# Kernel optimization log

Measured on AMD Instinct MI355X. Metric: run time of the kernel, lower is better.

## Reference

```python
import math
import jax, jax.numpy as jnp
from jax import lax
import numpy as np

D_MODEL = 1024
BATCH = 8
SEQ = 2048
DEPTH = 1
DEC_BATCH = 128
DEC_SEQ = 8
PAST_LEN = 16384

D_INNER = 2 * D_MODEL
HEAD_DIM = 64
N_HEADS = D_INNER // HEAD_DIM
N_GROUPS = 8
HEADS_PER_GROUP = N_HEADS // N_GROUPS
D_STATE = 128
CONV_W = 4
CONV_DIM = D_INNER + 2 * N_GROUPS * D_STATE
CHUNK = 128
POOL_DIM = D_MODEL
POOL_WINDOWS = (2, 4, 8, 16)
N_POOL_GROUPS = len(POOL_WINDOWS)
POOL_GC = POOL_DIM // N_POOL_GROUPS
POOL_BUF = max(POOL_WINDOWS) - 1
N_BRANCH = 2
IN_DIM = D_INNER + CONV_DIM + N_HEADS + POOL_DIM + N_BRANCH * D_MODEL
D_FF = 2816
PLE_DIM = 256
EPS = 1e-6


def _rmsnorm(x, g):
    xf = x.astype(jnp.float32)
    y = xf * lax.rsqrt(jnp.mean(xf * xf, axis=-1, keepdims=True) + EPS)
    return (y * g.astype(jnp.float32)).astype(x.dtype)


def _swiglu(u, w_gu, w_down):
    gate, up = jnp.split(u @ w_gu, 2, axis=-1)
    return (jax.nn.silu(gate) * up) @ w_down


def _ssd(x, dt, A, Bm, Cm, h0):
    b, l = x.shape[:2]
    q = min(CHUNK, l)
    nc = -(-l // q)
    pad = nc * q - l
    if pad:
        padw = lambda a: jnp.pad(a, [(0, 0), (0, pad)] + [(0, 0)] * (a.ndim - 2))
        x, dt, Bm, Cm = padw(x), padw(dt), padw(Bm), padw(Cm)
    rs = lambda a: a.reshape((b, nc, q) + a.shape[2:])
    x, dt, Bm, Cm = rs(x), rs(dt), rs(Bm), rs(Cm)
    a_cs = jnp.cumsum(dt * A, axis=2)
    causal = jnp.tril(jnp.ones((q, q), dtype=bool))
    diff = a_cs[:, :, :, None] - a_cs[:, :, None, :]
    decay = jnp.exp(jnp.where(causal[:, :, None, None], diff, -jnp.inf))
    cb = jnp.einsum('bcqgn,bcsgn->bcqsg', Cm, Bm).astype(jnp.float32)
    w_in = cb[..., None] * decay * dt[:, :, None]
    y_diag = jnp.einsum('bcqsgr,bcsgrp->bcqgrp', w_in, x)
    decay_s = jnp.exp(a_cs[:, :, -1:] - a_cs)
    xw = (decay_s * dt)[..., None] * x
    st = jnp.einsum('bcsgn,bcsgrp->bcgrpn', Bm, xw).astype(jnp.float32)
    chunk_decay = jnp.exp(a_cs[:, :, -1])

    def step(h, inp):
        d, s = inp
        return d[..., None, None] * h + s, h

    h_last, h_prev = lax.scan(step, h0.astype(jnp.float32),
                              (jnp.moveaxis(chunk_decay, 1, 0), jnp.moveaxis(st, 1, 0)))
    y_off = jnp.einsum('bcqgn,cbgrpn->bcqgrp', Cm, h_prev) * jnp.exp(a_cs)[..., None]
    y = (y_diag + y_off).reshape((b, nc * q) + x.shape[3:])[:, :l]
    return y, h_last


def _pool(v, prev, pos0):
    l = v.shape[1]
    ext = jnp.concatenate([prev.astype(v.dtype), v], axis=1)
    cs = jnp.cumsum(ext.astype(jnp.float32), axis=1)
    cs = jnp.pad(cs, [(0, 0), (1, 0), (0, 0)])
    t = jnp.arange(l)
    outs = []
    for gi, w in enumerate(POOL_WINDOWS):
        sl = slice(gi * POOL_GC, (gi + 1) * POOL_GC)
        s = cs[:, POOL_BUF + 1:POOL_BUF + 1 + l, sl] - cs[:, POOL_BUF + 1 - w:POOL_BUF + 1 - w + l, sl]
        cnt = jnp.minimum(pos0 + t + 1, w).astype(jnp.float32)
        outs.append(s / cnt[None, :, None])
    mean = jnp.concatenate(outs, axis=-1)
    return (mean - v.astype(jnp.float32)).astype(v.dtype), ext[:, -POOL_BUF:]


def _layer(x, p, ssm0, conv0, pool0, pos0,
           norm_ffn1, w_ffn1_gu, w_ffn1_down, norm_mix, w_in, conv_w, conv_b,
           dt_bias, a_log, d_skip, norm_ssd, w_ssd_out, w_pool_group, pool_scale,
           w_pool_out, w_o, norm_ffn2, w_ffn2_gu, w_ffn2_down, norm_ple, w_ple_gate, w_ple):
    b, l, _ = x.shape
    h = x + 0.5 * _swiglu(_rmsnorm(x, norm_ffn1), w_ffn1_gu, w_ffn1_down)
    u = _rmsnorm(h, norm_mix)
    proj = u @ w_in
    cuts = np.cumsum([D_INNER, CONV_DIM, N_HEADS, POOL_DIM]).tolist()
    z, xbc, dt_raw, v, gates = jnp.split(proj, cuts, axis=-1)
    ext = jnp.concatenate([conv0.astype(xbc.dtype), xbc], axis=1)
    conv = conv_b + sum(ext[:, k:k + l] * conv_w[k] for k in range(CONV_W))
    new_conv = ext[:, -(CONV_W - 1):]
    xbc = jax.nn.silu(conv)
    xs, Bm, Cm = jnp.split(xbc, [D_INNER, D_INNER + N_GROUPS * D_STATE], axis=-1)
    xs = xs.reshape(b, l, N_GROUPS, HEADS_PER_GROUP, HEAD_DIM)
    Bm = Bm.reshape(b, l, N_GROUPS, D_STATE)
    Cm = Cm.reshape(b, l, N_GROUPS, D_STATE)
    dt = jax.nn.softplus(dt_raw.astype(jnp.float32) + dt_bias.astype(jnp.float32))
    dt = dt.reshape(b, l, N_GROUPS, HEADS_PER_GROUP)
    A = -jnp.exp(a_log.astype(jnp.float32)).reshape(N_GROUPS, HEADS_PER_GROUP)
    h0 = ssm0.reshape(b, N_GROUPS, HEADS_PER_GROUP, HEAD_DIM, D_STATE)
    y, h_last = _ssd(xs, dt, A, Bm, Cm, h0)
    y = y + d_skip.reshape(N_GROUPS, HEADS_PER_GROUP)[..., None] * xs
    y = y.reshape(b, l, D_INNER).astype(x.dtype) * jax.nn.silu(z)
    y = _rmsnorm(y.reshape(b, l, N_GROUPS, D_INNER // N_GROUPS),
                 norm_ssd.reshape(N_GROUPS, D_INNER // N_GROUPS)).reshape(b, l, D_INNER)
    a_branch = y @ w_ssd_out
    pooled, new_pool = _pool(v, pool0, pos0)
    pooled = jnp.einsum('blgc,gcd->blgd', pooled.reshape(b, l, N_POOL_GROUPS, POOL_GC), w_pool_group)
    b_branch = (pooled.reshape(b, l, POOL_DIM) * pool_scale) @ w_pool_out
    g = jax.nn.sigmoid(gates.astype(jnp.float32)).reshape(b, l, N_BRANCH, D_MODEL).astype(x.dtype)
    h = h + (g[:, :, 0] * a_branch + g[:, :, 1] * b_branch) @ w_o
    h = h + 0.5 * _swiglu(_rmsnorm(h, norm_ffn2), w_ffn2_gu, w_ffn2_down)
    pg = jax.nn.sigmoid((_rmsnorm(h, norm_ple) @ w_ple_gate).astype(jnp.float32)).astype(x.dtype)
    h = h + pg * (p @ w_ple)
    new_ssm = h_last.reshape(b, N_HEADS, HEAD_DIM, D_STATE).astype(ssm0.dtype)
    return h, new_ssm, new_conv, new_pool


def setup_inputs(seed: int = 0) -> dict:
    key = jax.random.key(seed)
    ks = iter(jax.random.split(key, 48))
    f32 = jnp.float32
    nrm = lambda shape, s: jax.random.normal(next(ks), shape, f32) * s
    gain = lambda shape: 1.0 + nrm(shape, 0.02)
    d = {}
    d['x_prompt'] = nrm((BATCH, SEQ, D_MODEL), 1.0)
    d['x_sample'] = nrm((DEC_BATCH, DEC_SEQ, D_MODEL), 1.0)
    d['state_ssm'] = nrm((DEPTH, DEC_BATCH, N_HEADS, HEAD_DIM, D_STATE), 0.1)
    d['state_conv'] = nrm((DEPTH, DEC_BATCH, CONV_W - 1, CONV_DIM), 1.0)
    d['state_pool'] = nrm((DEPTH, DEC_BATCH, POOL_BUF, POOL_DIM), 1.0)
    d['p_prompt'] = nrm((DEPTH, BATCH, SEQ, PLE_DIM), 1.0)
    d['p_sample'] = nrm((DEPTH, DEC_BATCH, DEC_SEQ, PLE_DIM), 1.0)
    d['norm_ffn1'] = gain((DEPTH, D_MODEL))
    d['w_ffn1_gu'] = nrm((DEPTH, D_MODEL, 2 * D_FF), D_MODEL ** -0.5)
    d['w_ffn1_down'] = nrm((DEPTH, D_FF, D_MODEL), D_FF ** -0.5)
    d['norm_mix'] = gain((DEPTH, D_MODEL))
    d['w_in'] = nrm((DEPTH, D_MODEL, IN_DIM), D_MODEL ** -0.5)
    d['conv_w'] = nrm((DEPTH, CONV_W, CONV_DIM), CONV_W ** -0.5)
    d['conv_b'] = nrm((DEPTH, CONV_DIM), 0.01)
    dt0 = jnp.exp(jax.random.uniform(next(ks), (DEPTH, N_HEADS), f32,
                                     minval=math.log(1e-3), maxval=math.log(1e-1)))
    d['dt_bias'] = dt0 + jnp.log(-jnp.expm1(-dt0))
    d['a_log'] = jnp.log(jax.random.uniform(next(ks), (DEPTH, N_HEADS), f32, minval=1.0, maxval=16.0))
    d['d_skip'] = gain((DEPTH, N_HEADS))
    d['norm_ssd'] = gain((DEPTH, D_INNER))
    d['w_ssd_out'] = nrm((DEPTH, D_INNER, D_MODEL), D_INNER ** -0.5)
    d['w_pool_group'] = nrm((DEPTH, N_POOL_GROUPS, POOL_GC, POOL_GC), POOL_GC ** -0.5)
    d['pool_scale'] = gain((DEPTH, POOL_DIM))
    d['w_pool_out'] = nrm((DEPTH, POOL_DIM, D_MODEL), POOL_DIM ** -0.5)
    d['w_o'] = nrm((DEPTH, D_MODEL, D_MODEL), D_MODEL ** -0.5)
    d['norm_ffn2'] = gain((DEPTH, D_MODEL))
    d['w_ffn2_gu'] = nrm((DEPTH, D_MODEL, 2 * D_FF), D_MODEL ** -0.5)
    d['w_ffn2_down'] = nrm((DEPTH, D_FF, D_MODEL), D_FF ** -0.5)
    d['norm_ple'] = gain((DEPTH, D_MODEL))
    d['w_ple_gate'] = nrm((DEPTH, D_MODEL, D_MODEL), D_MODEL ** -0.5)
    d['w_ple'] = nrm((DEPTH, PLE_DIM, D_MODEL), PLE_DIM ** -0.5)
    d['norm_final'] = gain((D_MODEL,))
    return d


def reference(x_prompt, x_sample, state_ssm, state_conv, state_pool, p_prompt, p_sample,
              norm_ffn1, w_ffn1_gu, w_ffn1_down, norm_mix, w_in, conv_w, conv_b,
              dt_bias, a_log, d_skip, norm_ssd, w_ssd_out, w_pool_group, pool_scale,
              w_pool_out, w_o, norm_ffn2, w_ffn2_gu, w_ffn2_down, norm_ple, w_ple_gate,
              w_ple, norm_final):
    hp, hs = x_prompt, x_sample
    ssm_p, conv_p, pool_p, ssm_s, conv_s, pool_s = [], [], [], [], [], []
    for i in range(DEPTH):
        w = (norm_ffn1[i], w_ffn1_gu[i], w_ffn1_down[i], norm_mix[i], w_in[i], conv_w[i], conv_b[i],
             dt_bias[i], a_log[i], d_skip[i], norm_ssd[i], w_ssd_out[i], w_pool_group[i],
             pool_scale[i], w_pool_out[i], w_o[i], norm_ffn2[i], w_ffn2_gu[i], w_ffn2_down[i],
             norm_ple[i], w_ple_gate[i], w_ple[i])
        z_ssm = jnp.zeros((BATCH, N_HEADS, HEAD_DIM, D_STATE), state_ssm.dtype)
        z_conv = jnp.zeros((BATCH, CONV_W - 1, CONV_DIM), hp.dtype)
        z_pool = jnp.zeros((BATCH, POOL_BUF, POOL_DIM), hp.dtype)
        hp, s1, c1, q1 = _layer(hp, p_prompt[i], z_ssm, z_conv, z_pool, 0, *w)
        hs, s2, c2, q2 = _layer(hs, p_sample[i], state_ssm[i], state_conv[i], state_pool[i], PAST_LEN, *w)
        ssm_p.append(s1); conv_p.append(c1); pool_p.append(q1)
        ssm_s.append(s2); conv_s.append(c2); pool_s.append(q2)
    y_prompt = _rmsnorm(hp, norm_final)
    y_sample = _rmsnorm(hs, norm_final)
    return (y_prompt, y_sample, jnp.stack(ssm_p), jnp.stack(conv_p), jnp.stack(pool_p),
            jnp.stack(ssm_s), jnp.stack(conv_s), jnp.stack(pool_s))
```

## Files before the change

kernel.hip:

```cpp
#include <hip/hip_runtime.h>
#include <cstdio>
#include <cstdint>

#define REP_MASK 0x0
#ifndef MK_MULTI_LAUNCH
#define MK_MULTI_LAUNCH 0
#endif

#define GAS __attribute__((address_space(1)))
#define LAS __attribute__((address_space(3)))
typedef unsigned short bf16_t;
typedef short bf16x8 __attribute__((ext_vector_type(8)));
typedef float f32x4 __attribute__((ext_vector_type(4)));
typedef float f32x2 __attribute__((ext_vector_type(2)));
typedef unsigned u32x4 __attribute__((ext_vector_type(4)));
typedef unsigned u32x2 __attribute__((ext_vector_type(2)));
typedef GAS unsigned gu32;

constexpr int DM = 1024, BATCH = 8, SEQ = 2048, DECB = 128, DECS = 8;
constexpr int MP = BATCH * SEQ, MS = DECB * DECS, M = MP + MS;
constexpr int DI = 2048, HD = 64, NH = 32, NG = 8, HPG = 4, DSTATE = 128, CD = 4096;
constexpr int PD = 1024, PBUF = 15, DFF = 2816, PLE = 256;
constexpr int IN_DIM = 9248, NIN = 9472;
constexpr float EPS = 1e-6f;
// ... 30 lines not shown
__device__ __forceinline__ float bf2f(unsigned b) { return __builtin_bit_cast(float, b << 16); }
__device__ __forceinline__ float bflo(unsigned w) { return __builtin_bit_cast(float, w << 16); }
__device__ __forceinline__ float bfhi(unsigned w) { return __builtin_bit_cast(float, w & 0xffff0000u); }
typedef __bf16 bf16x2_t __attribute__((ext_vector_type(2)));
__device__ __forceinline__ unsigned cvt_pk_bf16(float lo, float hi) { const bf16x2_t v = {(__bf16)lo, (__bf16)hi}; return __builtin_bit_cast(unsigned, v); }
__device__ __forceinline__ float sigm_f(float x) { return __builtin_amdgcn_rcpf(1.0f + __expf(-x)); }
__device__ __forceinline__ float silu_f(float x) { return x * __builtin_amdgcn_rcpf(1.0f + __expf(-x)); }
__device__ __forceinline__ float wave_sum(float v) {
#pragma unroll
    for (int o = 1; o < 64; o <<= 1) v += __shfl_xor(v, o);
    return v;
}

struct Frame {
    LAS unsigned char* lds;
    volatile LAS unsigned* MISC;
    gu32* ctl;
    int tid, lane, wave, vcu, G;
    unsigned char* ws;
    float* out;
    const float* in[30];
};
enum { I_XP = 0, I_XS, I_SSM, I_CONV, I_POOL, I_PP, I_PS, I_NFFN1, I_WGU1, I_WD1, I_NMIX, I_WIN, I_CONVW, I_CONVB, I_DTB, I_ALOG, I_DSKIP, I_NSSD, I_WSSO, I_WPGRP, I_PSCALE,
       I_WPOUT, I_WO, I_NFFN2, I_WGU2, I_WD2, I_NPLE, I_WPG, I_WPLE, I_NFINAL };

namespace pg8 {
constexpr int BM = 256, BK = 64, HALF = 128, HTB = HALF * BK * 2, STAGE_BYTES = 8 * HTB, NXCD = 8, WGM = 4;
__host__ __device__ __forceinline__ int lds_byte(int r, int c) { const int st = (r >> 4) * 2 + (c >> 5), rr = r & 15, cc = c & 31, ob = rr * 64 + cc * 2; return st * 1024 + (ob ^ (((ob >> 9) & 1) << 5)); }
__host__ __device__ __forceinline__ void stage_rc(int b, int& R, int& C) { const int st = b / 1024, sb = b % 1024, swz = sb ^ (((sb >> 9) & 1) << 5); R = (st >> 1) * 16 + swz / 64; C = (st & 1) * 32 + (swz % 64) / 2; }
__host__ __device__ __forceinline__ int perm32(int rho) { const int n = rho >> 4, i = rho & 15; return 8 * (i >> 2) + 4 * n + (i & 3); }
struct Unit { int pm, pn; };
struct Gemm { const bf16_t* A; const bf16_t* Bt; int M, N, K; int lda; int a_pn_step; };
struct StaticOrder {
    int nM, nN, nwg, G, c;
    __host__ __device__ void init(int M_, int N_, int G_, int c_) { nM = M_ / BM; nN = N_ / BM; nwg = nM * nN; G = G_; c = c_; }
    __host__ __device__ void init_tail(int M_, int N_, int G_, int c_) { init(M_, N_, G_, (G_ - 1) - c_); }
    __host__ __device__ bool next(int i, Unit& u) const {
        const long L = (long)i * G + c; if (L >= nwg) return false;
        int wgid = (int)L; { const int q = nwg / NXCD, r = nwg % NXCD, xcd = wgid % NXCD, off = wgid / NXCD; wgid = (xcd < r ? xcd * (q + 1) : r * (q + 1) + (xcd - r) * q) + off; }
        const int nig = WGM * nN, gid = wgid / nig, fm = gid * WGM, gsz = (nM - fm) < WGM ? (nM - fm) : WGM;
        u.pm = fm + ((wgid % nig) % gsz); u.pn = (wgid % nig) / gsz; return true;
    }
};

enum EpiKind { EK_GU = 1, EK_RES = 2, EK_WIN = 3, EK_T1 = 4, EK_MERGE = 5, EK_BF16 = 6, EK_PLE = 7 };
struct Epi {
    const float* stats_in;
    float* stats_out;
    bf16_t* obf;
    float* of32;
    const float* res_p; const float* res_s;
    const bf16_t* res_bf;
    const bf16_t* gates;
    const bf16_t* q;
    bf16_t *Z, *XBC, *V, *GATES, *HALO; float* DT; const float* dt_bias; float *conv_p, *conv_s, *pool_p, *pool_s;
    int kind; int ldo; float coef; int pad;
};

__device__ __forceinline__ u32x4 pack8(const f32x4 a, const f32x4 b) { u32x4 w; w.x = cvt_pk_bf16(a[0], a[1]); w.y = cvt_pk_bf16(a[2], a[3]); w.z = cvt_pk_bf16(b[0], b[1]); w.w = cvt_pk_bf16(b[2], b[3]); return w; }
__device__ __forceinline__ void unpack8(const u32x4 w, f32x4& a, f32x4& b) { a = (f32x4){bflo(w.x), bfhi(w.x), bflo(w.y), bfhi(w.y)}; b = (f32x4){bflo(w.z), bfhi(w.z), bflo(w.w), bfhi(w.w)}; }

__device__ __forceinline__ float row_rs(const float* stats, int row) {
    if (!stats) return 1.0f;
    const GAS f32x4* sp = (const GAS f32x4*)(stats + (size_t)row * 16);
    const f32x4 a = sp[0], b = sp[1], c = sp[2], d = sp[3]; const f32x4 s = (a + b) + (c + d);
    return __builtin_amdgcn_rsqf(((s[0] + s[1]) + (s[2] + s[3])) * (1.0f / 1024.0f) + EPS);
}
__device__ __forceinline__ float softplus_f(float x) { const float e = __expf(-fabsf(x)); const float l = (e < 0.01f) ? e * (1.0f - e * (0.5f - e * (1.0f / 3.0f))) : __logf(1.0f + e); return fmaxf(x, 0.f) + l; }

__device__ __forceinline__ void epilogue(const Epi& E, const f32x4 (&acc)[2][2][4][2], const Unit& u, int wr, int wc, int fr, int fq) {
    const int rowb = u.pm * BM + wr * 64 + fr;
// ... 459 lines not shown
            const unsigned og = xb_add(&bar[XB_TOP], 1u);
            const unsigned tg = og / nx;
            if (og + 1u == (tg + 1u) * nx) xb_add(&bar[XB_TOPGEN], 1u);
            else XB_SPIN(xb_ld(&bar[XB_TOPGEN]) == tg, bar);
            __builtin_amdgcn_fence(__ATOMIC_ACQUIRE, "agent");
            xb_add(&bar[XB_XGEN(b.x)], 1u);
            asm volatile("s_waitcnt vmcnt(0)" ::: "memory");
        } else {
            XB_SPIN(xb_ld(&bar[XB_XGEN(b.x)]) == gen, bar);
            __builtin_amdgcn_fence(__ATOMIC_ACQUIRE, "agent");
            asm volatile("s_waitcnt vmcnt(0)" ::: "memory");
        }
    }
    __syncthreads();
}

__device__ __forceinline__ void p0_transpose_item(const float* W, int K, int N, const float* gain, bf16_t* WT, int k0, int n0, int drow0, LAS float* scr, int lane) {
#pragma unroll
    for (int i = 0; i < 8; ++i) { const int kk = 8 * i + (lane >> 3), nn = 4 * (lane & 7);
        f32x4 v = *(const GAS f32x4*)(W + (size_t)(k0 + kk) * N + n0 + nn);
        if (gain) v = v * *(const GAS float*)(gain + k0 + kk);
        scr[kk * 33 + nn] = v.x; scr[kk * 33 + nn + 1] = v.y; scr[kk * 33 + nn + 2] = v.z; scr[kk * 33 + nn + 3] = v.w; }
    LDS_WAIT(); asm volatile("" ::: "memory");
    const int c = lane & 7;
#pragma unroll
    for (int j = 0; j < 4; ++j) { const int n = (lane >> 3) + 8 * j; const LAS float* s = scr + (8 * c) * 33 + n;
        u32x4 o; o.x = pk2(s[0 * 33], s[1 * 33]); o.y = pk2(s[2 * 33], s[3 * 33]); o.z = pk2(s[4 * 33], s[5 * 33]); o.w = pk2(s[6 * 33], s[7 * 33]);
        *(GAS u32x4*)(WT + (size_t)(drow0 + n) * K + k0 + 8 * c) = o; }
    LDS_WAIT(); asm volatile("" ::: "memory");
}
__device__ __forceinline__ int map_gu(int n0) { return n0 < DFF ? (n0 / 128) * 256 + (n0 % 128) : ((n0 - DFF) / 128) * 256 + 128 + ((n0 - DFF) % 128); }
__device__ __forceinline__ int map_win(int n0) { return n0 < 6144 ? n0 : (n0 < 6176 ? 9216 + (n0 - 6144) : n0 - 32); }

__device__ __forceinline__ void p0_prologue(Frame& F) {
    LAS float* scr = (LAS float*)(F.lds + F.wave * 16384);
    const int gw = F.vcu * NWAVES + F.wave, NGW = F.G * NWAVES, lane = F.lane;
    bf16_t* const wgu1 = (bf16_t*)(F.ws + WS_WGU1); bf16_t* const wd1 = (bf16_t*)(F.ws + WS_WD1); bf16_t* const win = (bf16_t*)(F.ws + WS_WIN);
    bf16_t* const wsso = (bf16_t*)(F.ws + WS_WSSO); bf16_t* const wo = (bf16_t*)(F.ws + WS_WO); bf16_t* const wgu2 = (bf16_t*)(F.ws + WS_WGU2);
    bf16_t* const wd2 = (bf16_t*)(F.ws + WS_WD2); bf16_t* const wpg = (bf16_t*)(F.ws + WS_WPG); bf16_t* const wple = (bf16_t*)(F.ws + WS_WPLE);
    constexpr int I_GU = (DM / 64) * (2 * DFF / 32), I_D = (DFF / 64) * (DM / 32), I_IN = (DM / 64) * (IN_DIM / 32), I_SSO = (DI / 64) * (DM / 32), I_SQ = (DM / 64) * (DM / 32), I_PLE = (PLE / 64) * (DM / 32);
    constexpr int NITEMS = 2 * I_GU + 2 * I_D + I_IN + I_SSO + 3 * I_SQ + I_PLE;
    bf16_t* const wpot = (bf16_t*)(F.ws + WS_WPOT);
    for (int it = gw; it < NITEMS; it += NGW) {
        int r = it;
        if (r < I_GU) { const int nb = 2 * DFF / 32, kb = r / nb, n0 = (r % nb) * 32; p0_transpose_item(F.in[I_WGU1], DM, 2 * DFF, F.in[I_NFFN1], wgu1, kb * 64, n0, map_gu(n0), scr, lane); continue; } r -= I_GU;
        if (r < I_GU) { const int nb = 2 * DFF / 32, kb = r / nb, n0 = (r % nb) * 32; p0_transpose_item(F.in[I_WGU2], DM, 2 * DFF, F.in[I_NFFN2], wgu2, kb * 64, n0, map_gu(n0), scr, lane); continue; } r -= I_GU;
        if (r < I_D) { const int nb = DM / 32, kb = r / nb, n0 = (r % nb) * 32; p0_transpose_item(F.in[I_WD1], DFF, DM, nullptr, wd1, kb * 64, n0, n0, scr, lane); continue; } r -= I_D;
        if (r < I_D) { const int nb = DM / 32, kb = r / nb, n0 = (r % nb) * 32; p0_transpose_item(F.in[I_WD2], DFF, DM, nullptr, wd2, kb * 64, n0, n0, scr, lane); continue; } r -= I_D;
        if (r < I_IN) { const int nb = IN_DIM / 32, kb = r / nb, n0 = (r % nb) * 32; p0_transpose_item(F.in[I_WIN], DM, IN_DIM, F.in[I_NMIX], win, kb * 64, n0, map_win(n0), scr, lane); continue; } r -= I_IN;
        if (r < I_SSO) { const int nb = DM / 32, kb = r / nb, n0 = (r % nb) * 32; p0_transpose_item(F.in[I_WSSO], DI, DM, F.in[I_NSSD], wsso, kb * 64, n0, n0, scr, lane); continue; } r -= I_SSO;
        if (r < I_SQ) { const int nb = DM / 32, kb = r / nb, n0 = (r % nb) * 32; p0_transpose_item(F.in[I_WO], DM, DM, nullptr, wo, kb * 64, n0, n0, scr, lane); continue; } r -= I_SQ;
        if (r < I_SQ) { const int nb = DM / 32, kb = r / nb, n0 = (r % nb) * 32; p0_transpose_item(F.in[I_WPG], DM, DM, F.in[I_NPLE], wpg, kb * 64, n0, n0, scr, lane); continue; } r -= I_SQ;
        if (r < I_SQ) { const int nb = DM / 32, kb = r / nb, n0 = (r % nb) * 32; p0_transpose_item(F.in[I_WPOUT], PD, DM, F.in[I_PSCALE], wpot, kb * 64, n0, n0, scr, lane); continue; } r -= I_SQ;
        { const int nb = DM / 32, kb = r / nb, n0 = (r % nb) * 32; p0_transpose_item(F.in[I_WPLE], PLE, DM, nullptr, wple, kb * 64, n0, n0, scr, lane); }
    }
    {
        bf16_t* const wgrp = (bf16_t*)(F.ws + WS_WGRP); const float* Wg = F.in[I_WPGRP];
        for (int e = F.vcu * NTHREADS + F.tid; e < 4 * 256 * 256 / 8; e += F.G * NTHREADS) {
            const f32x4 a = *(const GAS f32x4*)(Wg + (size_t)e * 8), b = *(const GAS f32x4*)(Wg + (size_t)e * 8 + 4);
            u32x4 o; o.x = pk2(a.x, a.y); o.y = pk2(a.z, a.w); o.z = pk2(b.x, b.y); o.w = pk2(b.z, b.w);
            *(GAS u32x4*)(wgrp + (size_t)e * 8) = o; }
    }
    {
        bf16_t* const XB = (bf16_t*)(F.ws + WS_XB); bf16_t* const PB = (bf16_t*)(F.ws + WS_PB); float* const stA = (float*)(F.ws + WS_STATS_A);
        for (int m = gw; m < M; m += NGW) {
            const float* xrow = (m < MP) ? F.in[I_XP] + (size_t)m * DM : F.in[I_XS] + (size_t)(m - MP) * DM;
            const GAS f32x4* xr = (const GAS f32x4*)xrow + lane;
            f32x4 v[4]; float s = 0.f;
#pragma unroll
            for (int j = 0; j < 4; ++j) { v[j] = xr[64 * j]; s += (v[j].x * v[j].x + v[j].y * v[j].y) + (v[j].z * v[j].z + v[j].w * v[j].w); }
            s = wave_sum(s);
            GAS u32x2* o8 = (GAS u32x2*)(XB + (size_t)m * DM) + lane;
#pragma unroll
            for (int j = 0; j < 4; ++j) { u32x2 w; w.x = pk2(v[j].x, v[j].y); w.y = pk2(v[j].z, v[j].w); o8[64 * j] = w; }
            if (lane < 16) *(GAS float*)(stA + (size_t)m * 16 + lane) = (lane == 0) ? s : 0.f;
            const float* prow = (m < MP) ? F.in[I_PP] + (size_t)m * PLE : F.in[I_PS] + (size_t)(m - MP) * PLE;
            const f32x4 pv = *((const GAS f32x4*)prow + lane);
            u32x2 w; w.x = pk2(pv.x, pv.y); w.y = pk2(pv.z, pv.w); *((GAS u32x2*)(PB + (size_t)m * PLE) + lane) = w;
        }
    }
}


typedef short v4i16_t __attribute__((ext_vector_type(4)));
constexpr int IMG_B = 0, IMG_C = 32768, IMG_X = 65536, TAB_ACS = RING_BYTES + 1024, TAB_DT = TAB_ACS + 2048, TAB_SD = TAB_DT + 2048;
constexpr int NCHUNK = SEQ / 128;
template <bool XS> __device__ __forceinline__ int img_off(int row, int ch) { return XS ? 256 * row + 16 * (ch ^ ((row & 7) << 1)) : 256 * row + 16 * (ch ^ (((row & 3) << 2) | ((row >> 2) & 3))); }
// ... 343 lines not shown
                                if (sf == w) { if (sl > ql) val = 0.f; else if (sl == ql) val += Dh; } }
                            v[4 * hf + rg] = val; } }
                    u32x4 pk; pk.x = cvt_pk_bf16(v[0], v[1]); pk.y = cvt_pk_bf16(v[2], v[3]); pk.z = cvt_pk_bf16(v[4], v[5]); pk.w = cvt_pk_bf16(v[6], v[7]);
                    const bf16x8 wf = __builtin_bit_cast(bf16x8, pk);
#pragma unroll
                    for (int pf = 0; pf < 4; ++pf) {
                        const LAS unsigned char* const xb = F.lds + xbo[r & 1][pf] + (r >> 1) * 32768 + 8192 * ks;
                        const bf16x8 xf = tr_pair(xb, xb + 4096);
                        acc[r][pf] = __builtin_amdgcn_mfma_f32_16x16x32_bf16(xf, wf, acc[r][pf], 0, 0, 0); }
                }
            }
            LAS unsigned char* const stg = F.lds + IMG_C + w * 4096;
            bf16_t* const og = XBC + (row0 + q0 + (lane >> 4)) * CD + g * 256 + 8 * (lane & 15);
#pragma unroll
            for (int h = 0; h < 2; ++h) {
#pragma unroll
                for (int rr = 0; rr < 2; ++rr)
#pragma unroll
                    for (int pf = 0; pf < 4; ++pf) { const int r = 2 * h + rr, ch = 8 * rr + 2 * pf + (gq >> 1);
                        u32x2 o; o.x = cvt_pk_bf16(acc[r][pf][0], acc[r][pf][1]); o.y = cvt_pk_bf16(acc[r][pf][2], acc[r][pf][3]);
                        *(LAS u32x2*)(stg + ql * 256 + ((ch ^ ql) & 15) * 16 + (gq & 1) * 8) = o; }
                asm volatile("s_waitcnt lgkmcnt(0)" ::: "memory");
#pragma unroll
                for (int i = 0; i < 4; ++i) { const int row = 4 * i + (lane >> 4); const u32x4 v = *(const LAS u32x4*)(stg + row * 256 + (((lane & 15) ^ row) & 15) * 16); *(GAS u32x4*)(og + (size_t)(4 * i) * CD + 128 * h) = v; }
                asm volatile("s_waitcnt lgkmcnt(0)" ::: "memory");
            }
            if (gq == 0) *(GAS f32x4*)(EAQ + (row0 + q0 + ql) * 32 + g * HPG) = (f32x4){__expf(aq[0]), __expf(aq[1]), __expf(aq[2]), __expf(aq[3])};
        }
        asm volatile("" ::: "memory"); __builtin_amdgcn_sched_barrier(0);
        if (it + F.G < NIT) { const int it2 = it + F.G, g2 = it2 & 7, c2 = (it2 >> 3) & (NCHUNK - 1), b2 = it2 >> 7; const size_t row2 = (size_t)b2 * SEQ + (size_t)c2 * 128;
            ssd_conv_load(F, row2, b2, c2, g2, raw); ssd_tables_load(F, row2, g2, d0, d1); }
        {
            const int head = g * HPG + hr;
            bf16_t* const stp = ST + ((((size_t)b * NCHUNK + c) * NH + head) * HD) * DSTATE;
#pragma unroll
            for (int nh2 = 0; nh2 < 2; ++nh2) {
                f32x4 acc[2][4];
#pragma unroll
                for (int i = 0; i < 2; ++i)
#pragma unroll
                    for (int j = 0; j < 4; ++j) acc[i][j] = (f32x4){0.f, 0.f, 0.f, 0.f};
#pragma unroll
                for (int ks = 0; ks < 4; ++ks) {
                    asm volatile("" ::: "memory");
                    float sd[8];
#pragma unroll
                    for (int j = 0; j < 8; ++j) sd[j] = sdec[(32 * ks + 16 * (j >> 2) + 4 * gq + (j & 3)) * 4 + hr];
                    bf16x8 af[2], xf[4];
#pragma unroll
                    for (int nf = 0; nf < 2; ++nf) { const LAS unsigned char* p = F.lds + sbo[2 * nh2 + nf] + 8192 * ks; af[nf] = tr_pair(p, p + 4096); }
#pragma unroll
                    for (int pf = 0; pf < 4; ++pf) { const LAS unsigned char* p = F.lds + xbo[hr & 1][pf] + (hr >> 1) * 32768 + 8192 * ks;
                        const u32x4 xr = __builtin_bit_cast(u32x4, tr_pair(p, p + 4096));
                        u32x4 xs; xs.x = cvt_pk_bf16(bflo(xr.x) * sd[0], bfhi(xr.x) * sd[1]); xs.y = cvt_pk_bf16(bflo(xr.y) * sd[2], bfhi(xr.y) * sd[3]);
                        xs.z = cvt_pk_bf16(bflo(xr.z) * sd[4], bfhi(xr.z) * sd[5]); xs.w = cvt_pk_bf16(bflo(xr.w) * sd[6], bfhi(xr.w) * sd[7]);
                        xf[pf] = __builtin_bit_cast(bf16x8, xs); }
#pragma unroll
                    for (int nf = 0; nf < 2; ++nf)
#pragma unroll
                        for (int pf = 0; pf < 4; ++pf) acc[nf][pf] = __builtin_amdgcn_mfma_f32_16x16x32_bf16(af[nf], xf[pf], acc[nf][pf], 0, 0, 0);
                }
#pragma unroll
                for (int pf = 0; pf < 4; ++pf)
#pragma unroll
                    for (int nf = 0; nf < 2; ++nf) { u32x2 o; o.x = cvt_pk_bf16(acc[nf][pf][0], acc[nf][pf][1]); o.y = cvt_pk_bf16(acc[nf][pf][2], acc[nf][pf][3]);
                        *(GAS u32x2*)(stp + (size_t)(16 * pf + ql) * DSTATE + 64 * nh + 32 * nh2 + 16 * nf + 4 * gq) = o; }
            }
            if (F.tid < 4) *(GAS float*)(CDEC + ((size_t)b * NCHUNK + c) * NH + g * HPG + F.tid) = __expf(acs[127 * 4 + F.tid]);
        }
        __syncthreads();
    }
}
__device__ __forceinline__ void ssd_final_phase(Frame& F) {
    const bf16_t* const XBC = (const bf16_t*)(F.ws + WS_XBC); const bf16_t* const HP = (const bf16_t*)(F.ws + WS_HPREV); bf16_t* const ZY = (bf16_t*)(F.ws + WS_Z); const float* const EAQ = (const float*)(F.ws + WS_EAQ);
    const int w = F.wave, lane = F.lane, ql = lane & 15, gq = lane >> 4, q0 = 16 * w;
    int cfo[4], hbo[4];
#pragma unroll
    for (int ks = 0; ks < 4; ++ks) { cfo[ks] = IMG_C + img_off<false>(q0 + ql, 4 * ks + gq); hbo[ks] = img_off<false>(ql, 4 * ks + gq); }
    LAS unsigned char* const stg = F.lds + IMG_B + w * 4096;
    const int st_g = ((lane >> 4) * 256) + ((((lane & 15) ^ (lane >> 4))) * 16);
    u32x4 creg[4], hreg[8];
    constexpr int NIT = BATCH * NCHUNK * NG;
    auto loads = [&](int it) __attribute__((always_inline)) {
        const int g = it & 7, c = (it >> 3) & (NCHUNK - 1), b = it >> 7; const size_t row0 = (size_t)b * SEQ + (size_t)c * 128;
#pragma unroll
        for (int i = 0; i < 4; ++i) { const int e = F.tid + 512 * i; creg[i] = *(const GAS u32x4*)(XBC + (row0 + (e >> 4)) * CD + DI + NG * DSTATE + g * DSTATE + 8 * (e & 15)); }
        if (c > 0) { const u32x4* hsrc = (const u32x4*)(HP + ((((size_t)b * NCHUNK + c) * NH + g * HPG) * HD) * DSTATE) + F.tid;
#pragma unroll
            for (int i = 0; i < 8; ++i) hreg[i] = *(const GAS u32x4*)(hsrc + 512 * i); } };
    if (F.vcu < NIT) loads(F.vcu);
    for (int it = F.vcu; it < NIT; it += F.G) {
        const int g = it & 7, c = (it >> 3) & (NCHUNK - 1), b = it >> 7;
        const size_t row0 = (size_t)b * SEQ + (size_t)c * 128;
#pragma unroll
        for (int i = 0; i < 4; ++i) { const int e = F.tid + 512 * i; *(LAS u32x4*)(F.lds + IMG_C + img_off<false>(e >> 4, e & 15)) = creg[i]; }
        if (c > 0) {
#pragma unroll
            for (int i = 0; i < 8; ++i) { const int e = F.tid + 512 * i, hr_ = e >> 10, p_ = (e >> 4) & 63, ch_ = e & 15; *(LAS u32x4*)(F.lds + IMG_X + hr_ * 16384 + img_off<false>(p_, ch_)) = hreg[i]; } }
        __syncthreads();
// ... 225 lines not shown
    extern __shared__ __attribute__((aligned(16))) unsigned char lds[];
    Frame F;
    F.lds = (LAS unsigned char*)lds;
    F.MISC = (volatile LAS unsigned*)(F.lds + MISC_OFF);
    F.tid = threadIdx.x; F.lane = F.tid & 63; F.wave = __builtin_amdgcn_readfirstlane(F.tid >> 6);
    F.G = gridDim.x; { const int bx = blockIdx.x; F.vcu = (F.G % 8 == 0) ? (bx % 8) * (F.G / 8) + bx / 8 : bx; }
    F.ws = args.ws; F.out = args.out; F.ctl = (gu32*)(args.ws + WS_CTL);
#pragma unroll
    for (int i = 0; i < 30; ++i) F.in[i] = args.in[i];
    for (int u = F.tid; u < (LDS_BYTES - LDSCTL_OFF) / 4; u += NTHREADS) ((LAS unsigned*)(F.lds + LDSCTL_OFF))[u] = 0u;
    __syncthreads();
    const int lo = args.ph_lo, hi = args.ph_hi;
    XcdBarrier bar; bar.bar = (unsigned*)(F.ctl + CW_BAR); bar.x = 0; bar.st = nullptr;
    if (hi - lo > 1) bar = xcd_barrier_post((unsigned*)(F.ctl + CW_BAR), F.MISC + 8);
#ifndef PHMASK
#define PHMASK 0x1fff
#endif
#define IN(k) (((PHMASK >> (k)) & 1) && lo <= (k) && (k) < hi)
#define SEAM(k) do { if (IN(k) && IN((k) + 1)) xcd_barrier(bar); } while (0)
#define PH_BEGIN(k) if (IN(k)) { auto body_ = [&]() __attribute__((always_inline))
#define PH_END(k) ; body_(); if ((REP_MASK >> (k)) & 1) { xcd_barrier(bar); body_(); } } SEAM(k);

    bf16_t* const XB = (bf16_t*)(F.ws + WS_XB); bf16_t* const HB = (bf16_t*)(F.ws + WS_HB); bf16_t* const ACT = (bf16_t*)(F.ws + WS_ACT);
    bf16_t* const Zb = (bf16_t*)(F.ws + WS_Z); bf16_t* const XBCb = (bf16_t*)(F.ws + WS_XBC); bf16_t* const Vb = (bf16_t*)(F.ws + WS_V); bf16_t* const GATES = (bf16_t*)(F.ws + WS_GATES);
    bf16_t* const POOLED = (bf16_t*)(F.out + O_Y); bf16_t* const MERGED = (bf16_t*)(F.ws + WS_MERGED); bf16_t* const Qb = (bf16_t*)(F.ws + WS_Q); bf16_t* const PB = (bf16_t*)(F.ws + WS_PB);
    float* const T1 = (float*)(F.ws + WS_T1); float* const stA = (float*)(F.ws + WS_STATS_A); float* const stB = (float*)(F.ws + WS_STATS_B); float* const DTb = (float*)(F.ws + WS_DT);
    float* const H = F.out + O_Y;
    pg8::StaticOrder S;

    PH_BEGIN(0) { p0_prologue(F); } PH_END(0)
    PH_BEGIN(1) {
        pg8::Gemm g{XB, (const bf16_t*)(F.ws + WS_WGU1), M, 2 * DFF, DM, DM, 0}; S.init(M, 2 * DFF, F.G, (int)blockIdx.x);
        pg8::Epi E{}; E.kind = pg8::EK_GU; E.stats_in = stA; E.obf = ACT; E.ldo = DFF;
        pg8::gemm_phase(F.lds, g, S, E);
        pg8::Gemm g2{(const bf16_t*)(F.ws + WS_WPOT), (const bf16_t*)(F.ws + WS_WGRP), DM, DM, 256, DM, 256}; S.init_tail(DM, DM, F.G, (int)blockIdx.x);
        pg8::Epi E2{}; E2.kind = pg8::EK_BF16; E2.obf = (bf16_t*)(F.ws + WS_W2); E2.ldo = DM;
        pg8::gemm_phase(F.lds, g2, S, E2);
    } PH_END(1)
    PH_BEGIN(2) {
        pg8::Gemm g{ACT, (const bf16_t*)(F.ws + WS_WD1), M, DM, DFF, DFF, 0}; S.init(MP, DM, F.G, (int)blockIdx.x);
        pg8::Epi E{}; E.kind = pg8::EK_RES; E.coef = 0.5f; E.res_p = F.in[I_XP]; E.res_s = F.in[I_XS]; E.obf = HB; E.stats_out = stB;
        pg8::gemm_phase(F.lds, g, S, E);
        pg8::gemm_small(F.lds, g, E, MP, MS, F.G, (int)blockIdx.x);
    } PH_END(2)
    PH_BEGIN(3) {
        pg8::Gemm g{HB, (const bf16_t*)(F.ws + WS_WIN), M, NIN, DM, DM, 0}; S.init(M, NIN, F.G, (int)blockIdx.x);
        pg8::Epi E{}; E.kind = pg8::EK_WIN; E.stats_in = stB; E.Z = Zb; E.XBC = XBCb; E.V = Vb; E.GATES = GATES; E.HALO = (bf16_t*)(F.ws + WS_HALO); E.DT = DTb; E.dt_bias = F.in[I_DTB];
        E.conv_p = F.out + O_CONV_P; E.conv_s = F.out + O_CONV_S; E.pool_p = F.out + O_POOL_P; E.pool_s = F.out + O_POOL_S;
        pg8::gemm_phase(F.lds, g, S, E);
    } PH_END(3)
    PH_BEGIN(4) { ssd_local_phase(F); pool_phase(F); } PH_END(4)
    PH_BEGIN(5) { ssd_scan_phase(F);

        pg8::Gemm g{PB, (const bf16_t*)(F.ws + WS_WPLE), M, DM, PLE, PLE, 0}; S.init(MP, DM, F.G, (int)blockIdx.x);
        pg8::Epi E{}; E.kind = pg8::EK_BF16; E.obf = Qb; E.ldo = DM;
        pg8::gemm_phase(F.lds, g, S, E);
        pg8::gemm_small(F.lds, g, E, MP, MS, F.G, (int)blockIdx.x);
        } PH_END(5)
    PH_BEGIN(6) { ssd_final_phase(F); ssd_seq_phase(F); } PH_END(6)
    PH_BEGIN(7) {
        pg8::Gemm2 g{Zb, (const bf16_t*)(F.ws + WS_WSSO), POOLED, (const bf16_t*)(F.ws + WS_W2), DI, DI, DM, DM, DM}; S.init(MP, DM, F.G, (int)blockIdx.x);
        pg8::gemm_phase2(F.lds, g, S, GATES, MERGED);
        pg8::gemm_small2(F.lds, g, GATES, MERGED, MP, MS, F.G, (int)blockIdx.x);
    } PH_END(7)
    PH_BEGIN(8) {
        pg8::Gemm g{MERGED, (const bf16_t*)(F.ws + WS_WO), M, DM, DM, DM, 0}; S.init(MP, DM, F.G, (int)blockIdx.x);
        pg8::Epi E{}; E.kind = pg8::EK_RES; E.coef = 1.0f; E.res_bf = HB; E.obf = HB; E.stats_out = stA;
        pg8::gemm_phase(F.lds, g, S, E);
        pg8::gemm_small(F.lds, g, E, MP, MS, F.G, (int)blockIdx.x);
    } PH_END(8)
    PH_BEGIN(9) {
        pg8::Gemm g{HB, (const bf16_t*)(F.ws + WS_WGU2), M, 2 * DFF, DM, DM, 0}; S.init(M, 2 * DFF, F.G, (int)blockIdx.x);
        pg8::Epi E{}; E.kind = pg8::EK_GU; E.stats_in = stA; E.obf = ACT; E.ldo = DFF;
        pg8::gemm_phase(F.lds, g, S, E);
    } PH_END(9)
    PH_BEGIN(10) {
        pg8::Gemm g{ACT, (const bf16_t*)(F.ws + WS_WD2), M, DM, DFF, DFF, 0}; S.init(MP, DM, F.G, (int)blockIdx.x);
        pg8::Epi E{}; E.kind = pg8::EK_RES; E.coef = 0.5f; E.res_bf = HB; E.obf = HB; E.stats_out = stB;
        pg8::gemm_phase(F.lds, g, S, E);
        pg8::gemm_small(F.lds, g, E, MP, MS, F.G, (int)blockIdx.x);
    } PH_END(10)
    PH_BEGIN(11) {
// ... 39 lines not shown
```

Measured before the change: 1.499 ms.

## Defer weight transposes into GEMM phases and stage SSD state stores through LDS

The prologue now transposes only the weights that phase 1 needs: the first FFN gate/up matrix and the pooling output matrix. The remaining weight transposes move into phases 1 and 3. There they run on each workgroup after a staggered number of GEMM tiles, so they overlap with GEMM work instead of serialising ahead of it. The SSD chunk-state store is reorganised to write accumulators into a swizzled LDS staging buffer and then emit coalesced 16-byte global stores. The staggering depends on the phase barriers preceding the consumers of each deferred weight. It adds per-workgroup imbalance and a __syncthreads inside the GEMM phase.

```diff
diff --git a/kernel.hip b/kernel.hip
--- a/kernel.hip
+++ b/kernel.hip
@@ -86,11 +86,11 @@
 struct Unit { int pm, pn; };
 struct Gemm { const bf16_t* A; const bf16_t* Bt; int M, N, K; int lda; int a_pn_step; };
 struct StaticOrder {
-    int nM, nN, nwg, G, c;
-    __host__ __device__ void init(int M_, int N_, int G_, int c_) { nM = M_ / BM; nN = N_ / BM; nwg = nM * nN; G = G_; c = c_; }
+    int nM, nN, nwg, G, c, lim;
+    __host__ __device__ void init(int M_, int N_, int G_, int c_) { nM = M_ / BM; nN = N_ / BM; nwg = nM * nN; G = G_; c = c_; lim = nwg; }
     __host__ __device__ void init_tail(int M_, int N_, int G_, int c_) { init(M_, N_, G_, (G_ - 1) - c_); }
     __host__ __device__ bool next(int i, Unit& u) const {
-        const long L = (long)i * G + c; if (L >= nwg) return false;
+        const long L = (long)i * G + c; if (L >= lim) return false;
         int wgid = (int)L; { const int q = nwg / NXCD, r = nwg % NXCD, xcd = wgid % NXCD, off = wgid / NXCD; wgid = (xcd < r ? xcd * (q + 1) : r * (q + 1) + (xcd - r) * q) + off; }
         const int nig = WGM * nN, gid = wgid / nig, fm = gid * WGM, gsz = (nM - fm) < WGM ? (nM - fm) : WGM;
         u.pm = fm + ((wgid % nig) % gsz); u.pn = (wgid % nig) / gsz; return true;
@@ -616,27 +616,41 @@
 __device__ __forceinline__ int map_gu(int n0) { return n0 < DFF ? (n0 / 128) * 256 + (n0 % 128) : ((n0 - DFF) / 128) * 256 + 128 + ((n0 - DFF) % 128); }
 __device__ __forceinline__ int map_win(int n0) { return n0 < 6144 ? n0 : (n0 < 6176 ? 9216 + (n0 - 6144) : n0 - 32); }
 
+constexpr int TI_GU = (DM / 64) * (2 * DFF / 32), TI_D = (DFF / 64) * (DM / 32), TI_IN = (DM / 64) * (IN_DIM / 32), TI_SSO = (DI / 64) * (DM / 32), TI_SQ = (DM / 64) * (DM / 32), TI_PLE = (PLE / 64) * (DM / 32);
+constexpr int TI_H1 = TI_D + TI_IN;
+constexpr int TI_H3 = TI_GU + TI_D + TI_SSO + 2 * TI_SQ + TI_PLE;
+template <int PH> __device__ __forceinline__ void deferred_transposes(Frame& F) {
+    LAS float* scr = (LAS float*)(F.lds + F.wave * 16384);
+    const int gw = F.vcu * NWAVES + F.wave, NGW = F.G * NWAVES, lane = F.lane;
+    for (int it = gw; it < ((PH == 1) ? TI_H1 : TI_H3); it += NGW) {
+        int r = it;
+        const float* W; const float* gain = nullptr; int K, N, mapk = 0; size_t wso;
+        if (PH == 1) {
+            if (r < TI_D) { W = F.in[I_WD1]; K = DFF; N = DM; wso = WS_WD1; }
+            else { r -= TI_D; W = F.in[I_WIN]; K = DM; N = IN_DIM; gain = F.in[I_NMIX]; wso = WS_WIN; mapk = 2; }
+        } else {
+            if (r < TI_GU) { W = F.in[I_WGU2]; K = DM; N = 2 * DFF; gain = F.in[I_NFFN2]; wso = WS_WGU2; mapk = 1; }
+            else if ((r -= TI_GU) < TI_D) { W = F.in[I_WD2]; K = DFF; N = DM; wso = WS_WD2; }
+            else if ((r -= TI_D) < TI_SSO) { W = F.in[I_WSSO]; K = DI; N = DM; gain = F.in[I_NSSD]; wso = WS_WSSO; }
+            else if ((r -= TI_SSO) < TI_SQ) { W = F.in[I_WO]; K = DM; N = DM; wso = WS_WO; }
+            else if ((r -= TI_SQ) < TI_SQ) { W = F.in[I_WPG]; K = DM; N = DM; gain = F.in[I_NPLE]; wso = WS_WPG; }
+            else { r -= TI_SQ; W = F.in[I_WPLE]; K = PLE; N = DM; wso = WS_WPLE; }
+        }
+        const int nbk = N / 32, kb = r / nbk, n0 = (r % nbk) * 32; const int drow0 = (mapk == 1) ? map_gu(n0) : (mapk == 2) ? map_win(n0) : n0;
+        p0_transpose_item(W, K, N, gain, (bf16_t*)(F.ws + wso), kb * 64, n0, drow0, scr, lane);
+    }
+    __syncthreads();
+}
+
 __device__ __forceinline__ void p0_prologue(Frame& F) {
     LAS float* scr = (LAS float*)(F.lds + F.wave * 16384);
     const int gw = F.vcu * NWAVES + F.wave, NGW = F.G * NWAVES, lane = F.lane;
-    bf16_t* const wgu1 = (bf16_t*)(F.ws + WS_WGU1); bf16_t* const wd1 = (bf16_t*)(F.ws + WS_WD1); bf16_t* const win = (bf16_t*)(F.ws + WS_WIN);
-    bf16_t* const wsso = (bf16_t*)(F.ws + WS_WSSO); bf16_t* const wo = (bf16_t*)(F.ws + WS_WO); bf16_t* const wgu2 = (bf16_t*)(F.ws + WS_WGU2);
-    bf16_t* const wd2 = (bf16_t*)(F.ws + WS_WD2); bf16_t* const wpg = (bf16_t*)(F.ws + WS_WPG); bf16_t* const wple = (bf16_t*)(F.ws + WS_WPLE);
-    constexpr int I_GU = (DM / 64) * (2 * DFF / 32), I_D = (DFF / 64) * (DM / 32), I_IN = (DM / 64) * (IN_DIM / 32), I_SSO = (DI / 64) * (DM / 32), I_SQ = (DM / 64) * (DM / 32), I_PLE = (PLE / 64) * (DM / 32);
-    constexpr int NITEMS = 2 * I_GU + 2 * I_D + I_IN + I_SSO + 3 * I_SQ + I_PLE;
-    bf16_t* const wpot = (bf16_t*)(F.ws + WS_WPOT);
+    constexpr int NITEMS = TI_GU + TI_SQ;
+    bf16_t* const wgu1 = (bf16_t*)(F.ws + WS_WGU1); bf16_t* const wpot = (bf16_t*)(F.ws + WS_WPOT);
     for (int it = gw; it < NITEMS; it += NGW) {
         int r = it;
-        if (r < I_GU) { const int nb = 2 * DFF / 32, kb = r / nb, n0 = (r % nb) * 32; p0_transpose_item(F.in[I_WGU1], DM, 2 * DFF, F.in[I_NFFN1], wgu1, kb * 64, n0, map_gu(n0), scr, lane); continue; } r -= I_GU;
-        if (r < I_GU) { const int nb = 2 * DFF / 32, kb = r / nb, n0 = (r % nb) * 32; p0_transpose_item(F.in[I_WGU2], DM, 2 * DFF, F.in[I_NFFN2], wgu2, kb * 64, n0, map_gu(n0), scr, lane); continue; } r -= I_GU;
-        if (r < I_D) { const int nb = DM / 32, kb = r / nb, n0 = (r % nb) * 32; p0_transpose_item(F.in[I_WD1], DFF, DM, nullptr, wd1, kb * 64, n0, n0, scr, lane); continue; } r -= I_D;
-        if (r < I_D) { const int nb = DM / 32, kb = r / nb, n0 = (r % nb) * 32; p0_transpose_item(F.in[I_WD2], DFF, DM, nullptr, wd2, kb * 64, n0, n0, scr, lane); continue; } r -= I_D;
-        if (r < I_IN) { const int nb = IN_DIM / 32, kb = r / nb, n0 = (r % nb) * 32; p0_transpose_item(F.in[I_WIN], DM, IN_DIM, F.in[I_NMIX], win, kb * 64, n0, map_win(n0), scr, lane); continue; } r -= I_IN;
-        if (r < I_SSO) { const int nb = DM / 32, kb = r / nb, n0 = (r % nb) * 32; p0_transpose_item(F.in[I_WSSO], DI, DM, F.in[I_NSSD], wsso, kb * 64, n0, n0, scr, lane); continue; } r -= I_SSO;
-        if (r < I_SQ) { const int nb = DM / 32, kb = r / nb, n0 = (r % nb) * 32; p0_transpose_item(F.in[I_WO], DM, DM, nullptr, wo, kb * 64, n0, n0, scr, lane); continue; } r -= I_SQ;
-        if (r < I_SQ) { const int nb = DM / 32, kb = r / nb, n0 = (r % nb) * 32; p0_transpose_item(F.in[I_WPG], DM, DM, F.in[I_NPLE], wpg, kb * 64, n0, n0, scr, lane); continue; } r -= I_SQ;
-        if (r < I_SQ) { const int nb = DM / 32, kb = r / nb, n0 = (r % nb) * 32; p0_transpose_item(F.in[I_WPOUT], PD, DM, F.in[I_PSCALE], wpot, kb * 64, n0, n0, scr, lane); continue; } r -= I_SQ;
-        { const int nb = DM / 32, kb = r / nb, n0 = (r % nb) * 32; p0_transpose_item(F.in[I_WPLE], PLE, DM, nullptr, wple, kb * 64, n0, n0, scr, lane); }
+        if (r < TI_GU) { const int nb = 2 * DFF / 32, kb = r / nb, n0 = (r % nb) * 32; p0_transpose_item(F.in[I_WGU1], DM, 2 * DFF, F.in[I_NFFN1], wgu1, kb * 64, n0, map_gu(n0), scr, lane); continue; } r -= TI_GU;
+        { const int nb = DM / 32, kb = r / nb, n0 = (r % nb) * 32; p0_transpose_item(F.in[I_WPOUT], PD, DM, F.in[I_PSCALE], wpot, kb * 64, n0, n0, scr, lane); }
     }
     {
         bf16_t* const wgrp = (bf16_t*)(F.ws + WS_WGRP); const float* Wg = F.in[I_WPGRP];
@@ -1046,39 +1060,47 @@
             ssd_conv_load(F, row2, b2, c2, g2, raw); ssd_tables_load(F, row2, g2, d0, d1); }
         {
             const int head = g * HPG + hr;
-            bf16_t* const stp = ST + ((((size_t)b * NCHUNK + c) * NH + head) * HD) * DSTATE;
-#pragma unroll
-            for (int nh2 = 0; nh2 < 2; ++nh2) {
-                f32x4 acc[2][4];
-#pragma unroll
-                for (int i = 0; i < 2; ++i)
-#pragma unroll
-                    for (int j = 0; j < 4; ++j) acc[i][j] = (f32x4){0.f, 0.f, 0.f, 0.f};
+            bf16_t* const stp = ST + ((((size_t)b * NCHUNK + c) * NH + head) * HD) * DSTATE + 64 * nh;
+            LAS unsigned char* const stg = F.lds + IMG_C + w * 4096;
+#pragma unroll
+            for (int ph2 = 0; ph2 < 2; ++ph2) {
+                f32x4 acc[4][2];
+#pragma unroll
+                for (int i = 0; i < 4; ++i)
+#pragma unroll
+                    for (int j = 0; j < 2; ++j) acc[i][j] = (f32x4){0.f, 0.f, 0.f, 0.f};
 #pragma unroll
                 for (int ks = 0; ks < 4; ++ks) {
                     asm volatile("" ::: "memory");
                     float sd[8];
 #pragma unroll
                     for (int j = 0; j < 8; ++j) sd[j] = sdec[(32 * ks + 16 * (j >> 2) + 4 * gq + (j & 3)) * 4 + hr];
-                    bf16x8 af[2], xf[4];
-#pragma unroll
-                    for (int nf = 0; nf < 2; ++nf) { const LAS unsigned char* p = F.lds + sbo[2 * nh2 + nf] + 8192 * ks; af[nf] = tr_pair(p, p + 4096); }
-#pragma unroll
-                    for (int pf = 0; pf < 4; ++pf) { const LAS unsigned char* p = F.lds + xbo[hr & 1][pf] + (hr >> 1) * 32768 + 8192 * ks;
+                    bf16x8 af[4], xf[2];
+#pragma unroll
+                    for (int nf = 0; nf < 4; ++nf) { const LAS unsigned char* p = F.lds + sbo[nf] + 8192 * ks; af[nf] = tr_pair(p, p + 4096); }
+#pragma unroll
+                    for (int pf = 0; pf < 2; ++pf) { const LAS unsigned char* p = F.lds + xbo[hr & 1][2 * ph2 + pf] + (hr >> 1) * 32768 + 8192 * ks;
                         const u32x4 xr = __builtin_bit_cast(u32x4, tr_pair(p, p + 4096));
                         u32x4 xs; xs.x = cvt_pk_bf16(bflo(xr.x) * sd[0], bfhi(xr.x) * sd[1]); xs.y = cvt_pk_bf16(bflo(xr.y) * sd[2], bfhi(xr.y) * sd[3]);
                         xs.z = cvt_pk_bf16(bflo(xr.z) * sd[4], bfhi(xr.z) * sd[5]); xs.w = cvt_pk_bf16(bflo(xr.w) * sd[6], bfhi(xr.w) * sd[7]);
                         xf[pf] = __builtin_bit_cast(bf16x8, xs); }
 #pragma unroll
-                    for (int nf = 0; nf < 2; ++nf)
-#pragma unroll
-                        for (int pf = 0; pf < 4; ++pf) acc[nf][pf] = __builtin_amdgcn_mfma_f32_16x16x32_bf16(af[nf], xf[pf], acc[nf][pf], 0, 0, 0);
+                    for (int nf = 0; nf < 4; ++nf)
+#pragma unroll
+                        for (int pf = 0; pf < 2; ++pf) acc[nf][pf] = __builtin_amdgcn_mfma_f32_16x16x32_bf16(af[nf], xf[pf], acc[nf][pf], 0, 0, 0);
                 }
 #pragma unroll
-                for (int pf = 0; pf < 4; ++pf)
-#pragma unroll
-                    for (int nf = 0; nf < 2; ++nf) { u32x2 o; o.x = cvt_pk_bf16(acc[nf][pf][0], acc[nf][pf][1]); o.y = cvt_pk_bf16(acc[nf][pf][2], acc[nf][pf][3]);
-                        *(GAS u32x2*)(stp + (size_t)(16 * pf + ql) * DSTATE + 64 * nh + 32 * nh2 + 16 * nf + 4 * gq) = o; }
+                for (int pf = 0; pf < 2; ++pf)
+#pragma unroll
+                    for (int nf = 0; nf < 4; ++nf) { const int row = 16 * pf + ql, ch = 2 * nf + (gq >> 1);
+                        u32x2 o; o.x = cvt_pk_bf16(acc[nf][pf][0], acc[nf][pf][1]); o.y = cvt_pk_bf16(acc[nf][pf][2], acc[nf][pf][3]);
+                        *(LAS u32x2*)(stg + row * 128 + ((ch ^ row) & 7) * 16 + (gq & 1) * 8) = o; }
+                asm volatile("s_waitcnt lgkmcnt(0)" ::: "memory");
+#pragma unroll
+                for (int i = 0; i < 4; ++i) { const int row = 8 * i + (lane_ >> 3), ch = lane_ & 7;
+                    const u32x4 v = *(const LAS u32x4*)(stg + row * 128 + ((ch ^ row) & 7) * 16);
+                    *(GAS u32x4*)(stp + (size_t)(32 * ph2 + row) * DSTATE + 8 * ch) = v; }
+                asm volatile("s_waitcnt lgkmcnt(0)" ::: "memory");
             }
             if (F.tid < 4) *(GAS float*)(CDEC + ((size_t)b * NCHUNK + c) * NH + g * HPG + F.tid) = __expf(acs[127 * 4 + F.tid]);
         }
@@ -1370,7 +1392,12 @@
     PH_BEGIN(1) {
         pg8::Gemm g{XB, (const bf16_t*)(F.ws + WS_WGU1), M, 2 * DFF, DM, DM, 0}; S.init(M, 2 * DFF, F.G, (int)blockIdx.x);
         pg8::Epi E{}; E.kind = pg8::EK_GU; E.stats_in = stA; E.obf = ACT; E.ldo = DFF;
-        pg8::gemm_phase(F.lds, g, S, E);
+        const int u1 = 1 + (int)blockIdx.x % 5; S.lim = min(S.nwg, u1 * F.G);
+#pragma nounroll
+        for (int part = 0; part < 2; ++part) {
+            pg8::gemm_phase(F.lds, g, S, E);
+            if (part == 0) { deferred_transposes<1>(F); S.c += u1 * F.G; S.lim = S.nwg; }
+        }
         pg8::Gemm g2{(const bf16_t*)(F.ws + WS_WPOT), (const bf16_t*)(F.ws + WS_WGRP), DM, DM, 256, DM, 256}; S.init_tail(DM, DM, F.G, (int)blockIdx.x);
         pg8::Epi E2{}; E2.kind = pg8::EK_BF16; E2.obf = (bf16_t*)(F.ws + WS_W2); E2.ldo = DM;
         pg8::gemm_phase(F.lds, g2, S, E2);
@@ -1385,7 +1412,12 @@
         pg8::Gemm g{HB, (const bf16_t*)(F.ws + WS_WIN), M, NIN, DM, DM, 0}; S.init(M, NIN, F.G, (int)blockIdx.x);
         pg8::Epi E{}; E.kind = pg8::EK_WIN; E.stats_in = stB; E.Z = Zb; E.XBC = XBCb; E.V = Vb; E.GATES = GATES; E.HALO = (bf16_t*)(F.ws + WS_HALO); E.DT = DTb; E.dt_bias = F.in[I_DTB];
         E.conv_p = F.out + O_CONV_P; E.conv_s = F.out + O_CONV_S; E.pool_p = F.out + O_POOL_P; E.pool_s = F.out + O_POOL_S;
-        pg8::gemm_phase(F.lds, g, S, E);
+        const int u1 = 1 + (int)blockIdx.x % 9; S.lim = min(S.nwg, u1 * F.G);
+#pragma nounroll
+        for (int part = 0; part < 2; ++part) {
+            pg8::gemm_phase(F.lds, g, S, E);
+            if (part == 0) { deferred_transposes<3>(F); S.c += u1 * F.G; S.lim = S.nwg; }
+        }
     } PH_END(3)
     PH_BEGIN(4) { ssd_local_phase(F); pool_phase(F); } PH_END(4)
     PH_BEGIN(5) { ssd_scan_phase(F);
```

New measurement: 1.489 ms. No clear change (-0.6%).
